# Optimization experiments

Hardware: AMD Instinct MI355X
Metric: run time of the kernel (lower is better)

The kernel has to match this reference:

```python
import jax, jax.numpy as jnp
from jax import lax
import numpy as np

D_MODEL = 1024
BATCH = 8
SEQ = 2048
DEPTH = 4

GRID_W = 64
CTX_LEN = 256
HEAD_DIM = 64
ROPE_THETA = 10000.0
EPS = 1e-6
Q_BLOCK = 128

GLA_HEADS = D_MODEL // 128
GLA_DK = 32
GLA_DV = 64
GLA_RANK = 16
GLA_TAU = 16.0
GLA_CHUNK = 64
GLA_QK_W = GLA_HEADS * GLA_DK
GLA_V_W = GLA_HEADS * GLA_DV
B_HEADS = D_MODEL // 128
B_KV_HEADS = 2
C_HEADS = D_MODEL // HEAD_DIM
C_KV_HEADS = 2
WINDOW = 128
FFN_HIDDEN = -(-8 * D_MODEL // (3 * 256)) * 256

EVEN_WIDTHS = (GLA_QK_W, GLA_QK_W, GLA_V_W, GLA_V_W, GLA_RANK, GLA_RANK,
               B_HEADS * HEAD_DIM, B_KV_HEADS * HEAD_DIM, B_KV_HEADS * HEAD_DIM)
EVEN_IN = sum(EVEN_WIDTHS)
EVEN_MIX = GLA_V_W + B_HEADS * HEAD_DIM
ODD_WIDTHS = (C_HEADS * HEAD_DIM, C_KV_HEADS * HEAD_DIM, C_KV_HEADS * HEAD_DIM)
ODD_IN = sum(ODD_WIDTHS)
ODD_MIX = C_HEADS * HEAD_DIM
N_EVEN = (DEPTH + 1) // 2
N_ODD = DEPTH // 2


def rms_norm(x, g):
    xf = x.astype(jnp.float32)
    y = xf * lax.rsqrt(jnp.mean(xf * xf, axis=-1, keepdims=True) + EPS)
    return y.astype(x.dtype) * g


def modulate(h, shift, scale):
    return h * (1 + scale) + shift


def split_cols(t, widths):
    idx = np.cumsum(np.array(widths))[:-1].tolist()
    return jnp.split(t, idx, axis=-1)


def heads(t, n_heads):
    return t.reshape(t.shape[0], t.shape[1], n_heads, -1)


def rope_tables(n_tokens, dtype):
    rows = n_tokens // GRID_W
    r, cidx = jnp.meshgrid(jnp.arange(rows), jnp.arange(GRID_W), indexing="ij")
    row = r.reshape(-1).astype(jnp.float32)
    col = cidx.reshape(-1).astype(jnp.float32)
    half = HEAD_DIM // 2
    inv = ROPE_THETA ** (-jnp.arange(0, half, 2, dtype=jnp.float32) / half)
    ang_r = row[:, None] * inv[None]
    ang_c = col[:, None] * inv[None]
    ang = jnp.concatenate([ang_r, ang_r, ang_c, ang_c], axis=-1)
    return jnp.cos(ang)[:, None, :].astype(dtype), jnp.sin(ang)[:, None, :].astype(dtype)


def apply_rope(x, cos, sin):
    q = HEAD_DIM // 4
    x0, x1, x2, x3 = x[..., :q], x[..., q:2 * q], x[..., 2 * q:3 * q], x[..., 3 * q:]
    rot = jnp.concatenate([-x1, x0, -x3, x2], axis=-1)
    return x * cos + rot * sin


def gla_chunk_scan(q, k, v, gk, s0):
    bn, L, H, _ = q.shape
    dv = v.shape[-1]
    nc = L // GLA_CHUNK

    def to_chunks(t):
        return t.astype(jnp.float32).reshape(bn, nc, GLA_CHUNK, H, t.shape[-1]).transpose(1, 0, 3, 2, 4)

    lower = jnp.tril(jnp.ones((GLA_CHUNK, GLA_CHUNK), dtype=bool))

    def step(S, inp):
        qc, kc, vc, gc = inp
        b = jnp.cumsum(gc, axis=2)
        o_inter = jnp.einsum("bhik,bhkv->bhiv", qc * jnp.exp(b), S)
        diff = jnp.where(lower[:, :, None], b[:, :, :, None, :] - b[:, :, None, :, :], -jnp.inf)
        A = jnp.einsum("bhik,bhjk,bhijk->bhij", qc, kc, jnp.exp(diff))
        o_intra = jnp.einsum("bhij,bhjv->bhiv", A, vc)
        b_last = b[:, :, -1]
        S = S * jnp.exp(b_last)[..., None] + jnp.einsum(
            "bhjk,bhjv->bhkv", kc * jnp.exp(b_last[:, :, None] - b), vc)
        return S, o_intra + o_inter

    S, o = lax.scan(step, s0, (to_chunks(q), to_chunks(k), to_chunks(v), to_chunks(gk)))
    o = o.transpose(1, 0, 3, 2, 4).reshape(bn, L, H, dv)
    return o, S


def dense_block_attention(q, k, v):
    bn, L, H, D = q.shape
    hkv = k.shape[2]
    nb = L // Q_BLOCK
    qb = q.reshape(bn, nb, Q_BLOCK, hkv, H // hkv, D).transpose(1, 0, 2, 3, 4, 5)
    scale = D ** -0.5

    def one(qblk):
        s = jnp.einsum("bqhgd,bkhd->bhgqk", qblk, k).astype(jnp.float32) * scale
        p = jax.nn.softmax(s, axis=-1).astype(v.dtype)
        return jnp.einsum("bhgqk,bkhd->bqhgd", p, v)

    o = lax.map(one, qb)
    return o.transpose(1, 0, 2, 3, 4, 5).reshape(bn, L, H * D)


def window_sink_attention(q, k, v, kc, vc, sink):
    bn, L, H, D = q.shape
    hkv = k.shape[2]
    g = H // hkv
    nb = L // Q_BLOCK
    band = Q_BLOCK + 2 * WINDOW
    pad = ((0, 0), (WINDOW, WINDOW), (0, 0), (0, 0))
    kp, vp = jnp.pad(k, pad), jnp.pad(v, pad)
    qb = q.reshape(bn, nb, Q_BLOCK, hkv, g, D).transpose(1, 0, 2, 3, 4, 5)
    sink_l = sink.reshape(hkv, g).astype(jnp.float32)
    scale = D ** -0.5
    s_ctx_len = kc.shape[1]

    def one(args):
        n, qblk = args
        start = n * Q_BLOCK
        kb = lax.dynamic_slice_in_dim(kp, start, band, axis=1)
        vb = lax.dynamic_slice_in_dim(vp, start, band, axis=1)
        qpos = start + jnp.arange(Q_BLOCK)
        kpos = start - WINDOW + jnp.arange(band)
        valid = (jnp.abs(qpos[:, None] - kpos[None, :]) <= WINDOW) & (kpos >= 0)[None] & (kpos < L)[None]
        s_loc = jnp.einsum("bqhgd,bkhd->bhgqk", qblk, kb).astype(jnp.float32) * scale
        s_loc = jnp.where(valid, s_loc, -jnp.inf)
        s_ctx = jnp.einsum("bqhgd,bkhd->bhgqk", qblk, kc).astype(jnp.float32) * scale
        s_sink = jnp.broadcast_to(sink_l[None, :, :, None, None], s_loc.shape[:-1] + (1,))
        p = jax.nn.softmax(jnp.concatenate([s_loc, s_ctx, s_sink], axis=-1), axis=-1).astype(v.dtype)
        return (jnp.einsum("bhgqk,bkhd->bqhgd", p[..., :band], vb)
                + jnp.einsum("bhgqk,bkhd->bqhgd", p[..., band:band + s_ctx_len], vc))

    o = lax.map(one, (jnp.arange(nb), qb))
    return o.transpose(1, 0, 2, 3, 4, 5).reshape(bn, L, H * D)


def ctx_sink_attention(q, k, v, sink):
    bn, Lc, H, D = q.shape
    hkv = k.shape[2]
    g = H // hkv
    qg = q.reshape(bn, Lc, hkv, g, D)
    s = jnp.einsum("bqhgd,bkhd->bhgqk", qg, k).astype(jnp.float32) * D ** -0.5
    s_sink = jnp.broadcast_to(sink.reshape(hkv, g).astype(jnp.float32)[None, :, :, None, None], s.shape[:-1] + (1,))
    p = jax.nn.softmax(jnp.concatenate([s, s_sink], axis=-1), axis=-1)[..., :Lc].astype(v.dtype)
    return jnp.einsum("bhgqk,bkhd->bqhgd", p, v).reshape(bn, Lc, H * D)


def even_mixer(hx, hc, w_in, w_out, gk_w, gk_b, gla_g, qn_g, kn_g, cos, sin, with_ctx):
    def project(h):
        gq, gkk, gv, gg, lr_f, lr_b, bq, bk, bv = split_cols(h @ w_in, EVEN_WIDTHS)
        dec_f = jax.nn.log_sigmoid((lr_f @ gk_w[0] + gk_b[0]).astype(jnp.float32)) / GLA_TAU
        dec_b = jax.nn.log_sigmoid((lr_b @ gk_w[1] + gk_b[1]).astype(jnp.float32)) / GLA_TAU
        gla = (heads(gq, GLA_HEADS) * GLA_DK ** -0.5, heads(gkk, GLA_HEADS), heads(gv, GLA_HEADS),
               gg, heads(dec_f, GLA_HEADS), heads(dec_b, GLA_HEADS))
        att = (rms_norm(heads(bq, B_HEADS), qn_g), rms_norm(heads(bk, B_KV_HEADS), kn_g), heads(bv, B_KV_HEADS))
        return gla, att

    (qx, kx, vx, gx, dfx, dbx), (aqx, akx, avx) = project(hx)
    (qc, kc, vc, gc, dfc, dbc), (aqc, akc, avc) = project(hc)

    def flip(t):
        return t[:, ::-1]

    s0 = jnp.zeros((hc.shape[0], GLA_HEADS, GLA_DK, GLA_DV), jnp.float32)
    ocf, s_f = gla_chunk_scan(qc, kc, vc, dfc, s0)
    ocb, s_b = gla_chunk_scan(flip(qc), flip(kc), flip(vc), flip(dbc), s0)
    oxf, _ = gla_chunk_scan(qx, kx, vx, dfx, s_f)
    oxb, _ = gla_chunk_scan(flip(qx), flip(kx), flip(vx), flip(dbx), s_b)

    def gla_out(o, gate):
        o = rms_norm(o.astype(gate.dtype), gla_g) * jax.nn.silu(heads(gate, GLA_HEADS))
        return o.reshape(o.shape[0], o.shape[1], GLA_V_W)

    aqx, akx = apply_rope(aqx, cos, sin), apply_rope(akx, cos, sin)
    k_all = jnp.concatenate([akx, akc], axis=1)
    v_all = jnp.concatenate([avx, avc], axis=1)
    ax = dense_block_attention(aqx, k_all, v_all)
    ox = jnp.concatenate([gla_out(oxf + flip(oxb), gx), ax], axis=-1) @ w_out
    if not with_ctx:
        return ox, None
    ac = dense_block_attention(aqc, akc, avc)
    oc = jnp.concatenate([gla_out(ocf + flip(ocb), gc), ac], axis=-1) @ w_out
    return ox, oc


def odd_mixer(hx, hc, w_in, w_out, sink, cos, sin, with_ctx):
    qx, kx, vx = split_cols(hx @ w_in, ODD_WIDTHS)
    qc, kc, vc = split_cols(hc @ w_in, ODD_WIDTHS)
    qx = apply_rope(heads(qx, C_HEADS), cos, sin)
    kx = apply_rope(heads(kx, C_KV_HEADS), cos, sin)
    vx = heads(vx, C_KV_HEADS)
    qc, kc, vc = heads(qc, C_HEADS), heads(kc, C_KV_HEADS), heads(vc, C_KV_HEADS)
    ox = window_sink_attention(qx, kx, vx, kc, vc, sink) @ w_out
    if not with_ctx:
        return ox, None
    oc = ctx_sink_attention(qc, kc, vc, sink) @ w_out
    return ox, oc


def swiglu(h, w1, w3, w2):
    return (jax.nn.silu(h @ w1) * (h @ w3)) @ w2


def setup_inputs(seed: int = 0) -> dict:
    key = jax.random.key(seed)
    ks = jax.random.split(key, 24)

    def nrm(k, shape, scale):
        return jax.random.normal(k, shape, jnp.float32) * scale

    def gain(k, shape):
        return 1.0 + nrm(k, shape, 0.02)

    D = D_MODEL
    return {
        "x": nrm(ks[0], (BATCH, SEQ, D), 1.0),
        "c": nrm(ks[1], (BATCH, D), 1.0),
        "ctx": nrm(ks[2], (BATCH, CTX_LEN, D), 1.0),
        "c_ctx": nrm(ks[3], (D,), 1.0),
        "ada_w": nrm(ks[4], (DEPTH, D, 6 * D), D ** -0.5),
        "ada_b": nrm(ks[5], (DEPTH, 6 * D), 0.02),
        "norm1_g": gain(ks[6], (DEPTH, D)),
        "norm2_g": gain(ks[7], (DEPTH, D)),
        "ffn_w1": nrm(ks[8], (DEPTH, D, FFN_HIDDEN), D ** -0.5),
        "ffn_w3": nrm(ks[9], (DEPTH, D, FFN_HIDDEN), D ** -0.5),
        "ffn_w2": nrm(ks[10], (DEPTH, FFN_HIDDEN, D), FFN_HIDDEN ** -0.5),
        "mixab_w_in": nrm(ks[11], (N_EVEN, D, EVEN_IN), D ** -0.5),
        "mixab_w_out": nrm(ks[12], (N_EVEN, EVEN_MIX, D), EVEN_MIX ** -0.5),
        "gla_gk_w": nrm(ks[13], (N_EVEN, 2, GLA_RANK, GLA_QK_W), GLA_RANK ** -0.5),
        "gla_gk_b": nrm(ks[14], (N_EVEN, 2, GLA_QK_W), 0.02),
        "gla_norm_g": gain(ks[15], (N_EVEN, GLA_DV)),
        "attn_qnorm_g": gain(ks[16], (N_EVEN, HEAD_DIM)),
        "attn_knorm_g": gain(ks[17], (N_EVEN, HEAD_DIM)),
        "win_w_in": nrm(ks[18], (N_ODD, D, ODD_IN), D ** -0.5),
        "win_w_out": nrm(ks[19], (N_ODD, ODD_MIX, D), ODD_MIX ** -0.5),
        "win_sink": nrm(ks[20], (N_ODD, C_HEADS), 0.5),
        "final_g": gain(ks[21], (D,)),
    }


def reference(x, c, ctx, c_ctx, ada_w, ada_b, norm1_g, norm2_g, ffn_w1, ffn_w3, ffn_w2,
              mixab_w_in, mixab_w_out, gla_gk_w, gla_gk_b, gla_norm_g, attn_qnorm_g, attn_knorm_g,
              win_w_in, win_w_out, win_sink, final_g):
    n_tokens = x.shape[1]
    cos, sin = rope_tables(n_tokens, x.dtype)
    sc = jax.nn.silu(c)
    scc = jax.nn.silu(c_ctx)[None]
    xc = ctx
# ... rest of the reference not shown
```

## Files before the change

### kernel.hip

```cpp
#define DOWN_TWO_PASS 1
#define RESID_VIA_LDS 1
#define MK_PER_PHASE 0
#define KSPLIT_DOWN 4
#include <hip/hip_runtime.h>
#include <hip/hip_bf16.h>
#include <cstdio>
#include <cstdint>
#include <cmath>
namespace cfg {
constexpr int D = 1024, NB = 8, SEQ = 2048, CTX = 256, RB = SEQ + CTX  , M = NB * RB  , FFH = 2816;
constexpr int LDE = 2560  , LDO = 1280, DEPTH = 4;
constexpr float EPS = 1e-6f, LOG2E = 1.4426950408889634f, C2 = 0.125f * 1.4426950408889634f;
constexpr int E_GQ = 0, E_GK = 256, E_GV = 512, E_GG = 1024, E_BQ = 1536, E_BK = 2048, E_BV = 2176, E_LR = 2304;
constexpr int O_Q = 0, O_K = 1024, O_V = 1152;
}
__device__ __forceinline__ int olane() { int l; asm volatile("v_mbcnt_lo_u32_b32 %0, -1, 0\n\tv_mbcnt_hi_u32_b32 %0, -1, %0" : "=v"(l)); return l; }
__device__ __forceinline__ int obid() { int b = blockIdx.x; asm volatile("" : "+s"(b)); return b; }
__device__ __forceinline__ int ogrid() { int g = gridDim.x; asm volatile("" : "+s"(g)); return g; }
namespace xl {
template <int CTRL> __device__ __forceinline__ float dpp_mov(float v) { return __builtin_bit_cast(float, __builtin_amdgcn_update_dpp(0, __builtin_bit_cast(int, v), CTRL, 0xf, 0xf, false)); }
__device__ __forceinline__ float xor1(float v) { return dpp_mov<0xB1>(v); }
__device__ __forceinline__ float xor2(float v) { return dpp_mov<0x4E>(v); }
__device__ __forceinline__ float xor16(float v) { return __builtin_bit_cast(float, __builtin_amdgcn_ds_swizzle(__builtin_bit_cast(int, v), 0x401F)); }
__device__ __forceinline__ float add_xor32(float v) { const unsigned u = __builtin_bit_cast(unsigned, v); auto r = __builtin_amdgcn_permlane32_swap(u, u, false, false); return __builtin_bit_cast(float, (unsigned)r[0]) + __builtin_bit_cast(float, (unsigned)r[1]); }
__device__ __forceinline__ float sum8(float v) { v += xor1(v); v += xor2(v); v += dpp_mov<0x141>(v); return v; }
__device__ __forceinline__ float sum16(float v) { v = sum8(v); v += dpp_mov<0x140>(v); return v; }
__device__ __forceinline__ float sum64(float v) { v = sum16(v);
    const int i = __builtin_bit_cast(int, v);
    return (__builtin_bit_cast(float, __builtin_amdgcn_readlane(i, 0)) + __builtin_bit_cast(float, __builtin_amdgcn_readlane(i, 16))) + (__builtin_bit_cast(float, __builtin_amdgcn_readlane(i, 32)) + __builtin_bit_cast(float, __builtin_amdgcn_readlane(i, 48))); }
}
namespace fwpost { struct Ctx; __device__ __forceinline__ void run(const Ctx& c, int pm, int pn, int tid); }
namespace pg8 {
// ... 164 lines not shown
    StaticOrder so; int mode; int G, c, R, rem, sp, npairs, skew, lead, a; int i_lo = 0, i_hi = 0x7fffffff;
    __device__ void init(int mode_, int N, int G_, int c_, int K, int max_sp = 1, int skew_ = 0) {
        mode = mode_; so.init((mode_ == 0 ? 72 : (mode_ == 1 ? 64 : 8)) * BM, N, G_, c_); G = G_; c = c_; npairs = K / (2 * BK); skew = skew_;
        R = (so.nwg + G - 1) / G; rem = so.nwg - (R - 1) * G; sp = rem < G ? G / rem : 1; if (sp > max_sp) sp = max_sp; if (sp > npairs) sp = npairs; if (sp < 2) sp = 1;
        a = R; lead = 0; if (skew > 0) { const int left = so.nwg - a * (G - skew); lead = left > 0 ? (left + skew - 1) / skew : 0; sp = 1; }
#ifdef NO_KSPLIT
        sp = 1;
#endif
    }
    __device__ __forceinline__ bool next(int i_, Unit& u) const {
        const int i = i_ + i_lo; if (i >= i_hi) return false;
        u.kt0 = 0; u.nkt = 2 * npairs; u.sp = 1; u.sl = 0; u.ul = 0; u.ord = i; u.rl = 0;
        if (skew > 0) {
            long L;
            if (c >= skew) { if (i >= a) return false; L = (long)i * (G - skew) + (c - skew); if (L >= (long)a * (G - skew)) return false; }
            else { if (i >= lead) return false; L = (long)a * (G - skew) + (long)c * lead + i; }
            if (!so.at(L, u)) return false;
        } else if (i < R - 1 || sp == 1) { if (!so.next(i, u)) return false; }
        else { if (i > R - 1 || c >= rem * sp) return false;
            const int sl = c / rem, ul = c - sl * rem; if (!so.at((long)(R - 1) * G + ul, u)) return false;
            const int base = npairs / sp, extra = npairs - base * sp;
            u.sp = sp; u.sl = sl; u.ul = ul; u.kt0 = 2 * (sl * base + (sl < extra ? sl : extra)); u.nkt = 2 * (base + (sl < extra ? 1 : 0)); }
        if (mode == 1) u.pm += u.pm >> 3; else if (mode == 2) u.pm = 9 * u.pm + 8;
        return true; }
    __device__ __forceinline__ void a_ready(const Unit&) const {}
    __device__ __forceinline__ void done(const Unit&) const {}
};
__device__ __forceinline__ void st_sc1(float* p, const f32x4 v) { asm volatile("global_store_dwordx4 %0, %1, off sc1\n\ts_nop 1" :: "v"(p), "v"(v) : "memory"); }
template <class Epi, int SP> __device__ __forceinline__ void split_reduce(const Unit& u, const Epi& E, const float* s0, int tid) {
    const int r0 = (256 * u.sl) / SP, r1 = (256 * (u.sl + 1)) / SP; constexpr int CW = Epi::SLAB_W / 4;
    for (int idx = tid; idx < (r1 - r0) * CW; idx += 512) {
        const int row = r0 + idx / CW, c = (idx % CW) * 4; const float* p = s0 + (size_t)row * 256 + c;
        f32x4 a = (f32x4){0.f, 0.f, 0.f, 0.f}, b = (f32x4){0.f, 0.f, 0.f, 0.f};
#pragma unroll
        for (int s = 0; s < SP; ++s) { a += *(const f32x4*)(p + (size_t)s * 65536); if (Epi::PAIR) b += *(const f32x4*)(p + (size_t)s * 65536 + 128); }
        E.slab(u, row, c, a, b);
    }
}
template <class Epi> __device__ __forceinline__ void split_epilogue(const f32x4 (&acc)[2][2][4][2], const Unit& u, const Epi& E, const Gemm& g, int tid, int wr, int wc, int fr, int fq) {
    float* s0 = g.slab + (size_t)u.ul * u.sp * 65536; float* my = s0 + (size_t)u.sl * 65536;
#pragma unroll
    for (int ai = 0; ai < 2; ++ai)
#pragma unroll
        for (int m = 0; m < 4; ++m) { float* rp = my + (size_t)(ai * HALF + wr * 64 + m * 16 + fr) * 256 + wc * 32;
#pragma unroll
            for (int bj = 0; bj < 2; ++bj)
#pragma unroll
                for (int n = 0; n < 2; ++n) st_sc1(rp + bj * HALF + (Epi::PERM ? 8 * fq + 4 * n : 16 * n + 4 * fq), acc[ai][bj][m][n]); }
    asm volatile("s_waitcnt vmcnt(0)" ::: "memory");
    __syncthreads();
    if (tid == 0) {
        unsigned* cw = g.cnt + 16 * u.ul;
        __hip_atomic_fetch_add(cw, 1u, __ATOMIC_RELAXED, __HIP_MEMORY_SCOPE_AGENT);
        unsigned spin = 0;
        while (__hip_atomic_load(cw, __ATOMIC_RELAXED, __HIP_MEMORY_SCOPE_AGENT) < (unsigned)u.sp) { __builtin_amdgcn_s_sleep(2); if (++spin > (1u << 22)) break; }
        __builtin_amdgcn_fence(__ATOMIC_ACQUIRE, "agent");
        asm volatile("s_waitcnt vmcnt(0)" ::: "memory");
    }
    __syncthreads();
    switch (u.sp) {
        case 2: split_reduce<Epi, 2>(u, E, s0, tid); break; case 3: split_reduce<Epi, 3>(u, E, s0, tid); break; case 4: split_reduce<Epi, 4>(u, E, s0, tid); break; case 5: split_reduce<Epi, 5>(u, E, s0, tid); break;
        case 6: split_reduce<Epi, 6>(u, E, s0, tid); break; case 7: split_reduce<Epi, 7>(u, E, s0, tid); break; default: split_reduce<Epi, 8>(u, E, s0, tid); break; }
}
template <class Epi, class Sched, bool ALIGN_EPI = false, bool SP2 = false>
__device__ __forceinline__ void gemm_phase(PG8_LAS unsigned char* lds, const Gemm g, const Sched& S, const Epi& E, const int tid) {
    const int wid = __builtin_amdgcn_readfirstlane(tid >> 6), lane = tid & 63, wr = wid >> 2, wc = wid & 3, fr = lane & 15, fq = lane >> 4;
    const int K = g.K;
    unsigned voffA[2], voffB[2];
#pragma unroll
    for (int i = 0; i < 2; ++i) { int R, C; stage_rc(tid * 16 + i * 8192, R, C); const int Rb = Epi::PERM ? ((R & ~31) + perm32(R & 31)) : R;
        voffA[i] = (unsigned)(R * K + C) * 2u; voffB[i] = (unsigned)(Rb * K + C) * 2u; }
    unsigned voffR[2]; { const int frl = wid * 2 + (lane >> 5), Lc = (lane & 31) ^ frl; voffR[0] = (unsigned)(frl * 2048 + Lc * 16); voffR[1] = (unsigned)((frl + 64) * 2048 + Lc * 16); }
    static_assert(!Epi::RESID_LDS || SP2, "the residual staging is written for the SP2 loop");
    const size_t kstep = (size_t)(BK * 2);
    const size_t hstep = (size_t)HALF * K * 2;
    const size_t tstep = 2 * hstep;
    const unsigned ldsw = (unsigned)wid * 1024u;
    const int aoff = lds_byte(wr * 64 + fr, fq * 8), boff = lds_byte(wc * 32 + fr, fq * 8);
#define PG8_SA(b, h) (((b) * 2 + (h)) * HTB)
#define PG8_SB(b, h) ((4 + (b) * 2 + (h)) * HTB)
#define PG8_STAGE(bufoff, gbase, voff) do { _Pragma("unroll") for (int _i = 0; _i < 2; ++_i) \
// ... 373 lines not shown
__device__ __forceinline__ float bf2f(unsigned short v) { return __builtin_bit_cast(float, (unsigned)v << 16); }
__device__ __forceinline__ unsigned short f2bf(float f) { unsigned u = __builtin_bit_cast(unsigned, f); return (unsigned short)((u + 0x7fffu + ((u >> 16) & 1u)) >> 16); }
__device__ __forceinline__ unsigned pk2(float lo, float hi) { return (unsigned)f2bf(lo) | ((unsigned)f2bf(hi) << 16); }
__device__ __forceinline__ int crow(int r, int hi) { return (r & 3) + 8 * (r >> 2) + 4 * hi; }
__device__ __forceinline__ s16x4 vtr(const GLAS char* p) { return __builtin_bit_cast(s16x4, __builtin_amdgcn_ds_read_tr16_b64_v4i16((GLAS v4i16_t*)p)); }
#define GLA_MFMA(a, b, c) __builtin_amdgcn_mfma_f32_32x32x16_bf16(a, b, c, 0, 0, 0)
#define GLA_LDSWAIT() asm volatile("s_waitcnt lgkmcnt(0)" ::: "memory")

struct Ctx {
    const bf16* P;
    float* DEC;
    const float* LR; const float* gkw; const float* gkb;
    size_t mbase;
    int h, bh;
    bf16* US; bf16* SB; float* DD;
    bf16* MIX; const float* gg;
};

template <int CTRL, int ROWMASK> __device__ __forceinline__ float dpp_add(float v) {
    return v + __builtin_bit_cast(float, __builtin_amdgcn_update_dpp(0, __builtin_bit_cast(int, v), CTRL, ROWMASK, 0xf, false)); }
__device__ __forceinline__ float scan64(float v) {
    v = dpp_add<0x111, 0xf>(v); v = dpp_add<0x112, 0xf>(v); v = dpp_add<0x114, 0xf>(v); v = dpp_add<0x118, 0xf>(v);
    v = dpp_add<0x142, 0xa>(v); v = dpp_add<0x143, 0xc>(v); return v; }
__device__ __forceinline__ float sum32(float v) {
    v = dpp_add<0xB1, 0xf>(v); v = dpp_add<0x4E, 0xf>(v); v = dpp_add<0x141, 0xf>(v); v = dpp_add<0x140, 0xf>(v); return v + xl::xor16(v); }
__device__ __forceinline__ void load_g(const float* gp, float (&g)[32]) {
#pragma unroll
    for (int j = 0; j < 8; ++j) { const f32x4 v = *(const f32x4*)(gp + 4 * j); g[4 * j] = v[0]; g[4 * j + 1] = v[1]; g[4 * j + 2] = v[2]; g[4 * j + 3] = v[3]; } }
__device__ __forceinline__ void load_row32(const bf16* p, float (&x)[32]) {
#pragma unroll
    for (int j = 0; j < 4; ++j) { const u32x4 w = *(const u32x4*)(p + 8 * j);
#pragma unroll
        for (int q = 0; q < 4; ++q) { x[8 * j + 2 * q] = __builtin_bit_cast(float, w[q] << 16); x[8 * j + 2 * q + 1] = __builtin_bit_cast(float, w[q] & 0xffff0000u); } } }
__device__ __forceinline__ void load_vtile(const bf16* vp  , GLAS char* vt, int lane) {
#pragma unroll
    for (int p = 0; p < 8; ++p) {
        const u32x4 v = *(const u32x4*)(vp + (size_t)(16 * (p & 3) + (lane >> 2)) * LD + (p >> 2) * 32 + (lane & 3) * 8);
        *(GLAS u32x4*)(vt + p * 1024 + lane * 16) = v;
    }
}
template <int DIR> __device__ __forceinline__ void stage_a(const Ctx& X, int c, GLAS char* wl, int lane_in) {
    int lane = lane_in; asm volatile("" : "+v"(lane));
    const int r32 = lane & 31, hi = lane >> 5;
    GLAS char* khT = wl; GLAS char* vt = wl + 32 * KH_STRIDE;
    const size_t row = X.mbase + 64 * c + lane;
    float g[32], kk[32];
    load_row32(X.P + (size_t)(64 * c + lane) * LD + cfg::E_GK + X.h * 32, kk);
    {
        GLAS float* wsl = (GLAS float*)(wl + 32 * KH_STRIDE + 8192);
        { const int r = lane >> 2, q = (lane & 3) * 8; const float* src = X.gkw + (size_t)(DIR * 16 + r) * 256 + X.h * 32 + q;
          *(GLAS f32x4*)(wsl + r * 32 + q) = *(const f32x4*)src; *(GLAS f32x4*)(wsl + r * 32 + q + 4) = *(const f32x4*)(src + 4);
          if (lane < 8) *(GLAS f32x4*)(wsl + 512 + lane * 4) = *(const f32x4*)(X.gkb + DIR * 256 + X.h * 32 + lane * 4); }
        float lr[16];
#pragma unroll
        for (int j = 0; j < 4; ++j) { const f32x4 v = *(const f32x4*)(X.LR + row * 32 + DIR * 16 + 4 * j); lr[4 * j] = v[0]; lr[4 * j + 1] = v[1]; lr[4 * j + 2] = v[2]; lr[4 * j + 3] = v[3]; }
        GLA_LDSWAIT();
#pragma unroll
        for (int k4 = 0; k4 < 8; ++k4) {
            f32x4 x = *(const GLAS f32x4*)(wsl + 512 + 4 * k4);
#pragma unroll
            for (int r = 0; r < 16; ++r) x += lr[r] * *(const GLAS f32x4*)(wsl + r * 32 + 4 * k4);
#pragma unroll
            for (int q = 0; q < 4; ++q) g[4 * k4 + q] = (fminf(x[q], 0.f) - __logf(1.f + __expf(-fabsf(x[q])))) * (1.f / 16.f);
            *(f32x4*)(X.DEC + ((size_t)DIR * M + row) * 256 + X.h * 32 + 4 * k4) = (f32x4){g[4 * k4], g[4 * k4 + 1], g[4 * k4 + 2], g[4 * k4 + 3]};
        }
    }
    load_vtile(X.P + (size_t)(64 * c) * LD + cfg::E_GV + X.h * 64, vt, lane);
    const size_t slot = ((size_t)(X.bh * 2 + DIR) * 36 + c);
    float dd[32];
#pragma unroll
    for (int i = 0; i < 32; ++i) {
        const float b = scan64(g[i]);
        const float T = __builtin_bit_cast(float, __builtin_amdgcn_readlane(__builtin_bit_cast(int, b), 63));
        const float w = ex(DIR == 0 ? T - b : b - g[i]);
        dd[i] = ex(T);
        *(GLAS unsigned short*)(khT + i * KH_STRIDE + lane * 2) = f2bf(kk[i] * w);
    }
    if (lane == 0) {
#pragma unroll
        for (int j = 0; j < 8; ++j) *(f32x4*)(X.DD + slot * 32 + 4 * j) = (f32x4){dd[4 * j], dd[4 * j + 1], dd[4 * j + 2], dd[4 * j + 3]};
    }
    GLA_LDSWAIT();
    f32x16 u0 = f32x16{}, u1 = f32x16{};
    const GLAS char* vb = vt + ((lane >> 4) & 1) * 32 + (lane & 3) * 8 + (8 * hi + ((lane & 15) >> 2)) * 64;
#pragma unroll
    for (int s = 0; s < 4; ++s) {
        const bf16x8 a = *(const GLAS bf16x8*)(khT + r32 * KH_STRIDE + (16 * s + 8 * hi) * 2);
        const s16x4 l0 = vtr(vb + s * 1024), h0 = vtr(vb + s * 1024 + 256), l1 = vtr(vb + 4096 + s * 1024), h1 = vtr(vb + 4096 + s * 1024 + 256);
        u0 = GLA_MFMA(a, ((bf16x8){l0[0], l0[1], l0[2], l0[3], h0[0], h0[1], h0[2], h0[3]}), u0);
        u1 = GLA_MFMA(a, ((bf16x8){l1[0], l1[1], l1[2], l1[3], h1[0], h1[1], h1[2], h1[3]}), u1);
    }
    bf16* up = X.US + slot * 2048;
#pragma unroll
    for (int g4 = 0; g4 < 4; ++g4) {
        *(u32x2*)(up + (r32) * 32 + 8 * g4 + 4 * hi) = (u32x2){pk2(u0[4 * g4], u0[4 * g4 + 1]), pk2(u0[4 * g4 + 2], u0[4 * g4 + 3])};
        *(u32x2*)(up + (r32 + 32) * 32 + 8 * g4 + 4 * hi) = (u32x2){pk2(u1[4 * g4], u1[4 * g4 + 1]), pk2(u1[4 * g4 + 2], u1[4 * g4 + 3])};
    }
    GLA_LDSWAIT();
}
constexpr int C_KT = 0, C_QT = 64 * KT_STRIDE, C_VT = 128 * KT_STRIDE, C_WAVE = C_VT + 8192;
__device__ __forceinline__ void unpack_row32(const u32x4 (&w4)[4], float (&x)[32]) {
#pragma unroll
    for (int j = 0; j < 4; ++j)
#pragma unroll
        for (int q = 0; q < 4; ++q) { x[8 * j + 2 * q] = __builtin_bit_cast(float, w4[j][q] << 16); x[8 * j + 2 * q + 1] = __builtin_bit_cast(float, w4[j][q] & 0xffff0000u); } }
template <int DIR, bool PF> __device__ __forceinline__ void stage_c_dir(const Ctx& X, int c, GLAS char* wl, int lane_in, f32x16 (&o)[2][2], float (&g)[32], const u32x4 (&kraw)[4], const u32x4 (&qraw)[4], const float* gnp, float (&gn)[32]) {
    int lane = lane_in; asm volatile("" : "+v"(lane));
    const int r32 = lane & 31, hi = lane >> 5;
    GLAS char* kt = wl + C_KT; GLAS char* qt = wl + C_QT; GLAS char* vt = wl + C_VT;
    {
        float x[32];
        unpack_row32(kraw, x);
#pragma unroll
        for (int i = 0; i < 32; ++i) {
            float b = scan64(g[i]);
            if (DIR == 1) { const float T = __builtin_bit_cast(float, __builtin_amdgcn_readlane(__builtin_bit_cast(int, b), 63)); b = T - b + g[i]; }
            const float e = ex(b);
            x[i] *= __builtin_amdgcn_rcpf(e);
            g[i] = e * QS;
        }
#pragma unroll
        for (int j = 0; j < 4; ++j) *(GLAS u32x4*)(kt + lane * KT_STRIDE + 16 * j) = (u32x4){pk2(x[8 * j], x[8 * j + 1]), pk2(x[8 * j + 2], x[8 * j + 3]), pk2(x[8 * j + 4], x[8 * j + 5]), pk2(x[8 * j + 6], x[8 * j + 7])};
        unpack_row32(qraw, x);
#pragma unroll
        for (int j = 0; j < 4; ++j) *(GLAS u32x4*)(qt + lane * KT_STRIDE + 16 * j) = (u32x4){pk2(x[8 * j] * g[8 * j], x[8 * j + 1] * g[8 * j + 1]), pk2(x[8 * j + 2] * g[8 * j + 2], x[8 * j + 3] * g[8 * j + 3]),
                                                                                           pk2(x[8 * j + 4] * g[8 * j + 4], x[8 * j + 5] * g[8 * j + 5]), pk2(x[8 * j + 6] * g[8 * j + 6], x[8 * j + 7] * g[8 * j + 7])};
    }
    if (PF) load_g(gnp, gn);
    GLA_LDSWAIT();
    const bf16* sp = X.SB + ((size_t)(X.bh * 2 + DIR) * 36 + c) * 2048;
    bf16x8 sf[2][2];
#pragma unroll
    for (int s = 0; s < 2; ++s) { sf[s][0] = *(const bf16x8*)(sp + (r32) * 32 + 16 * s + 8 * hi); sf[s][1] = *(const bf16x8*)(sp + (r32 + 32) * 32 + 16 * s + 8 * hi); }
    const GLAS char* vb = vt + ((lane >> 4) & 1) * 32 + (lane & 3) * 8 + (4 * hi + ((lane & 15) >> 2)) * 64;
#pragma unroll
    for (int qh = 0; qh < 2; ++qh) {
        constexpr bool dummy = false; (void)dummy;
        const bool use0 = !(DIR == 1 && qh == 1), use1 = !(DIR == 0 && qh == 0);
        f32x16 p0 = f32x16{}, p1 = f32x16{};
        bf16x8 bq[2];
#pragma unroll
        for (int s = 0; s < 2; ++s) {
            bq[s] = *(const GLAS bf16x8*)(qt + (32 * qh + r32) * KT_STRIDE + (16 * s + 8 * hi) * 2);
            if (use0) { const bf16x8 a0 = *(const GLAS bf16x8*)(kt + r32 * KT_STRIDE + (16 * s + 8 * hi) * 2); p0 = GLA_MFMA(a0, bq[s], p0); }
            if (use1) { const bf16x8 a1 = *(const GLAS bf16x8*)(kt + (32 + r32) * KT_STRIDE + (16 * s + 8 * hi) * 2); p1 = GLA_MFMA(a1, bq[s], p1); }
        }
        const int iq = 32 * qh + r32;
#pragma unroll
        for (int r = 0; r < 16; ++r) { const int j0 = crow(r, hi), j1 = 32 + j0;
            if (DIR == 0) { if (use0 && j0 > iq) p0[r] = 0.f; if (use1 && j1 > iq) p1[r] = 0.f; } else { if (use0 && j0 < iq) p0[r] = 0.f; if (use1 && j1 < iq) p1[r] = 0.f; } }
#pragma unroll
        for (int ks = 0; ks < 4; ++ks) {
            if ((ks < 2) ? !use0 : !use1) continue;
            const f32x16& p = (ks < 2) ? p0 : p1; const int r0 = (ks & 1) * 8;
            const u32x4 pw = (u32x4){pk2(p[r0], p[r0 + 1]), pk2(p[r0 + 2], p[r0 + 3]), pk2(p[r0 + 4], p[r0 + 5]), pk2(p[r0 + 6], p[r0 + 7])};
            const bf16x8 pa = __builtin_bit_cast(bf16x8, pw);
            const s16x4 l0 = vtr(vb + ks * 1024), h0 = vtr(vb + ks * 1024 + 512), l1 = vtr(vb + 4096 + ks * 1024), h1 = vtr(vb + 4096 + ks * 1024 + 512);
            o[qh][0] = GLA_MFMA(pa, ((bf16x8){l0[0], l0[1], l0[2], l0[3], h0[0], h0[1], h0[2], h0[3]}), o[qh][0]);
            o[qh][1] = GLA_MFMA(pa, ((bf16x8){l1[0], l1[1], l1[2], l1[3], h1[0], h1[1], h1[2], h1[3]}), o[qh][1]);
        }
#pragma unroll
        for (int s = 0; s < 2; ++s) { o[qh][0] = GLA_MFMA(bq[s], sf[s][0], o[qh][0]); o[qh][1] = GLA_MFMA(bq[s], sf[s][1], o[qh][1]); }
    }
    GLA_LDSWAIT();
}
__device__ __forceinline__ void stage_c(const Ctx& X, int c, GLAS char* wl, int lane_in) {
    int lane = lane_in; asm volatile("" : "+v"(lane));
    f32x16 o[2][2]; o[0][0] = f32x16{}; o[0][1] = f32x16{}; o[1][0] = f32x16{}; o[1][1] = f32x16{};
    float g0[32], g1[32]; u32x4 kraw[4], qraw[4];
    { const size_t row = X.mbase + 64 * c + lane; const bf16* pr = X.P + (size_t)(64 * c + lane) * LD + X.h * 32;
      load_g(X.DEC + ((size_t)0 * M + row) * 256 + X.h * 32, g0);
#pragma unroll
      for (int j = 0; j < 4; ++j) { kraw[j] = *(const u32x4*)(pr + cfg::E_GK + 8 * j); qraw[j] = *(const u32x4*)(pr + cfg::E_GQ + 8 * j); } }
    load_vtile(X.P + (size_t)(64 * c) * LD + cfg::E_GV + X.h * 64, wl + C_VT, lane);
    stage_c_dir<0, true>(X, c, wl, lane, o, g0, kraw, qraw, X.DEC + ((size_t)1 * M + X.mbase + 64 * c + lane) * 256 + X.h * 32, g1);
    stage_c_dir<1, false>(X, c, wl, lane, o, g1, kraw, qraw, nullptr, g0);
    asm volatile("" : "+v"(lane));
    const int r32 = lane & 31, hi = lane >> 5;
    const float gn0 = X.gg[r32], gn1 = X.gg[r32 + 32];
    GLAS char* stg = wl;
#pragma unroll
    for (int qh = 0; qh < 2; ++qh)
#pragma unroll
        for (int r = 0; r < 16; ++r) {
            const float ss = sum32(o[qh][0][r] * o[qh][0][r] + o[qh][1][r] * o[qh][1][r]);
            const float rs = __builtin_amdgcn_rsqf(ss * (1.f / 64.f) + cfg::EPS);
            GLAS char* rp = stg + (32 * qh + crow(r, hi)) * KH_STRIDE + r32 * 2;
            *(GLAS unsigned short*)rp = f2bf(o[qh][0][r] * rs * gn0); *(GLAS unsigned short*)(rp + 64) = f2bf(o[qh][1][r] * rs * gn1);
        }
    GLA_LDSWAIT();
    const bf16* gp = X.P + (size_t)(64 * c + lane) * LD + cfg::E_GG + X.h * 64; bf16* mp = X.MIX + (X.mbase + 64 * c + lane) * 1024 + X.h * 64;
    u32x4 gv[8];
#pragma unroll
    for (int j = 0; j < 8; ++j) gv[j] = *(const u32x4*)(gp + 8 * j);
#pragma unroll
    for (int j = 0; j < 8; ++j) {
        const u32x4 ov = *(const GLAS u32x4*)(stg + lane * KH_STRIDE + 16 * j); u32x4 res;
#pragma unroll
        for (int q = 0; q < 4; ++q) {
            const float a0 = __builtin_bit_cast(float, gv[j][q] << 16), a1 = __builtin_bit_cast(float, gv[j][q] & 0xffff0000u);
            const float v0 = __builtin_bit_cast(float, ov[q] << 16), v1 = __builtin_bit_cast(float, ov[q] & 0xffff0000u);
            res[q] = pk2(v0 * (a0 * __builtin_amdgcn_rcpf(1.f + ex(-a0))), v1 * (a1 * __builtin_amdgcn_rcpf(1.f + ex(-a1))));
        }
        *(u32x4*)(mp + 8 * j) = res;
    }
    GLA_LDSWAIT();
}
__device__ __forceinline__ Ctx ctx_of(const Ctx& B0, int bh) { Ctx X = B0; const int b = bh >> 3; X.h = bh & 7; X.bh = bh; X.mbase = (size_t)b * cfg::RB; X.P = B0.P + (size_t)b * cfg::RB * LD; return X; }
// ... 189 lines not shown
#pragma unroll
            for (int k = 0; k < 32; ++k)
#pragma unroll
                for (int j = 0; j < 9; ++j) acc[j] += sc[j * 1024 + wave * 128 + k0 + k] * wv[k]; }
#pragma unroll
        for (int j = 0; j < 9; ++j) part[(wave * 9 + j) * 64 + lane] = acc[j];
        __syncthreads();
        for (int o = tid; o < 576; o += 512) { const int j = o >> 6, c = o & 63; float s = 0.f;
#pragma unroll
            for (int w8 = 0; w8 < 8; ++w8) s += part[(w8 * 9 + j) * 64 + c];
            mod[((size_t)l * 9 + j) * 6144 + cg * 64 + c] = s + A->in[I_ADAB][l * 6144 + cg * 64 + c]; }
        __syncthreads();
    }
}
__device__ __forceinline__ void p0_item(const float* W, int Nsrc, int srccol, int k0, bf16* WT, int K, int dstrow, LAS float* scr, int lane) {
    if (srccol >= 0) {
        float v[32]; const float* wp = W + (size_t)(k0 + (lane >> 5)) * Nsrc + srccol + (lane & 31);
#pragma unroll
        for (int i = 0; i < 32; ++i) v[i] = __builtin_nontemporal_load(wp + (size_t)(2 * i) * Nsrc);
#pragma unroll
        for (int i = 0; i < 32; ++i) scr[(2 * i + (lane >> 5)) * 33 + (lane & 31)] = v[i];
    } else {
#pragma unroll 8
        for (int i = 0; i < 32; ++i) { const int kk = 2 * i + (lane >> 5); scr[kk * 33 + (lane & 31)] = 0.f; }
    }
    LDS_WAIT(); asm volatile("" ::: "memory");
    const int c = lane & 7;
#pragma unroll
    for (int j = 0; j < 4; ++j) { const int n = (lane >> 3) + 8 * j; const LAS float* s = scr + (8 * c) * 33 + n;
        v4u o; o.x = pk2(s[0 * 33], s[1 * 33]); o.y = pk2(s[2 * 33], s[3 * 33]); o.z = pk2(s[4 * 33], s[5 * 33]); o.w = pk2(s[6 * 33], s[7 * 33]);
        *(GAS v4u*)(WT + (size_t)(dstrow + n) * K + k0 + 8 * c) = o; }
    LDS_WAIT(); asm volatile("" ::: "memory");
}
__device__ __forceinline__ void conv_layer(ArgP A, int l, LAS unsigned char* lds, int wslot, int nslots, int lane, int wave) {
    LAS float* scr = (LAS float*)(lds + wave * 16384);
    constexpr int IT_E = 16 * 80, IT_O = 16 * 40, IT_OUT = 16 * 32, IT_13 = 16 * 176, IT_2 = 44 * 32;
    const int odd = l & 1, i = l >> 1;
    const int it_in = odd ? IT_O : IT_E, total = it_in + IT_OUT + IT_13 + IT_2; const size_t w_in_b = odd ? W_IN_O : W_IN_E;
    bf16* wl = (bf16*)(A->ws + WS_W + w_layer_off(l));
    for (int it = wslot; it < total; it += nslots) {
        int r = it;
        if (r < it_in) {
            const int nblk = odd ? 40 : 80, kb = r / nblk, nb = r % nblk, d0 = 32 * nb;
            if (odd) p0_item(A->in[I_OIN] + (size_t)i * D * LDO, LDO, d0, 64 * kb, wl, D, d0, scr, lane);
            else { const int sc = d0 < 1536 ? d0 : (d0 < 2304 ? d0 + 32 : (d0 == 2304 ? 1536 : -1)); p0_item(A->in[I_EIN] + (size_t)i * D * 2336, 2336, sc, 64 * kb, wl, D, d0, scr, lane); }
            continue; }
        r -= it_in;
        if (r < IT_OUT) { const int kb = r / 32, nb = r % 32; p0_item((odd ? A->in[I_OOUT] : A->in[I_EOUT]) + (size_t)i * D * D, D, 32 * nb, 64 * kb, (bf16*)((unsigned char*)wl + w_in_b), D, 32 * nb, scr, lane); continue; }
        r -= IT_OUT;
        if (r < IT_13) { const int kb = r / 176, nb = r % 176, d0 = 32 * nb, tile = d0 >> 8, within = d0 & 255;
            const float* src = (within < 128 ? A->in[I_W1] : A->in[I_W3]) + (size_t)l * D * FFH;
            p0_item(src, FFH, 128 * tile + (within & 127), 64 * kb, (bf16*)((unsigned char*)wl + w_in_b + W_OUT), D, d0, scr, lane); continue; }
        r -= IT_13;
        { const int kb = r / 32, nb = r % 32; p0_item(A->in[I_W2] + (size_t)l * FFH * D, D, 32 * nb, 64 * kb, (bf16*)((unsigned char*)wl + w_in_b + W_OUT + W_13), FFH, 32 * nb, scr, lane); }
    }
}
__device__ __forceinline__ void p0_tab(ArgP A, int tid) {
    float2* tab = (float2*)(A->ws + WS_TAB);
    for (int e = tid; e < 1024; e += 512) {
        const int p = e >> 4, i = e & 15;
        const float inv = __builtin_amdgcn_exp2f(-(float)(2 * i) * (1.f / 32.f) * 13.287712379549449f);
        const float x = (float)p * inv;
        const float q = __builtin_rintf(x * 0.63661977236758f);
        float r = __builtin_fmaf(-q, 1.5703125f, x); r = __builtin_fmaf(-q, 4.837512969970703125e-4f, r); r = __builtin_fmaf(-q, 7.549789954891882e-8f, r);
        const int qi = ((int)q) & 3; const float r2 = r * r;
        const float s = r + r * r2 * (-1.6666654611e-1f + r2 * (8.3321608736e-3f + r2 * (-1.9515295891e-4f)));
        const float c = 1.f - 0.5f * r2 + r2 * r2 * (4.166664568298827e-2f + r2 * (-1.388731625493765e-3f + r2 * 2.443315711809948e-5f));
        float cs, sn;
        if (qi == 0) { cs = c; sn = s; } else if (qi == 1) { cs = -s; sn = c; } else if (qi == 2) { cs = -c; sn = -s; } else { cs = s; sn = -c; }
        tab[e] = make_float2(cs, sn);
    }
}

// ... 202 lines not shown
#define REPEAT_OK(ph) true
#else
#define REPEAT_OK(ph) ((ph) == 0 || (ph) == N_PHASES - 1 || (((((ph) - 1) / PH_PER_LAYER) & 1) == REPEAT_PARITY))
#endif
#ifndef KSPLIT_DOWN
#define KSPLIT_DOWN 8
#endif
__global__ void __launch_bounds__(NWAVES * 64, 2) fwd(Args A_) {
    extern __shared__ __attribute__((aligned(16))) unsigned char lds[];
    LAS unsigned char* ldsl = (LAS unsigned char*)lds;
    volatile LAS unsigned* MISC = (volatile LAS unsigned*)(ldsl + MISC_OFF);
    for (int u = threadIdx.x; u < (LDS_BYTES - GLA_LDS_BYTES) / 4; u += NWAVES * 64) ((LAS unsigned*)(ldsl + GLA_LDS_BYTES))[u] = 0u;
    __syncthreads();
    const int wave_s = __builtin_amdgcn_readfirstlane(threadIdx.x >> 6);
    const int ph_lo = A_.ph_lo, ph_hi = A_.ph_hi;
    gu32* ctl = (gu32*)(A_.ws + WS_CTL);
    XcdBarrier bar; bar.bar = (unsigned*)(ctl + CW_BAR); bar.x = 0; bar.st = nullptr;
    const bool multi = (ph_hi - ph_lo) > 1;
    if (multi) bar = xcd_barrier_post((unsigned*)(ctl + CW_BAR), MISC + 8);
    int rep_ = 0;
#pragma nounroll
    for (int ph = ph_lo; ph < ph_hi; ++ph) {
        if (!phase_active(ph)) continue;
        ArgP A = (ArgP)__builtin_amdgcn_kernarg_segment_ptr(); asm volatile("" : "+s"(A));
        const int lane = olane(), wave = wave_s, tid = wave * 64 + lane;
        const int G = ogrid(), bx = obid(), vcu = (G % 8 == 0) ? (bx % 8) * (G / 8) + bx / 8 : bx;
        const int gw = vcu * NWAVES + wave, NGW = G * NWAVES;
        if (ph == 0) {
#ifndef NO_P0M
            p0_mods(A, ldsl, 0, 1, vcu, G, tid, lane, wave);
#endif
            __syncthreads();
#ifndef NO_P0W
            conv_layer(A, 0, ldsl, gw, NGW, lane, wave);
#endif
#ifndef NO_P0T
            if (vcu == G - 1) p0_tab(A, tid);
#endif
        } else if (ph == N_PHASES - 1) {
            final_phase(A, gw, NGW, lane);
        } else {
            const int l = (ph - 1) / PH_PER_LAYER, s = (ph - 1) - l * PH_PER_LAYER, i = l >> 1; const bool odd = l & 1, with_ctx = l < DEPTH - 1;
            unsigned char* wl = A->ws + WS_W + w_layer_off(l); const size_t w_in_b = odd ? W_IN_O : W_IN_E;
            const float* mod = (const float*)(A->ws + WS_MOD) + (size_t)l * 9 * 6144;
            if (s == S_NORM1) { cb_layer(A, 0, ldsl, gw, NGW, tid, lane); xg_phase(A, gw, NGW, lane); }
            else if (s == S_G1) {
                pg8::Gemm g{(const pg8::bf16_t*)(A->ws + WS_HN), (const pg8::bf16_t*)wl, M, odd ? LDO : LDE, D, (float*)(A->ws + WS_SLAB), (unsigned*)(A->ws + WS_CTL) + CW_SPLIT + (4 * l + 0) * 2048};
                pg8::RowSched S; S.init(0, odd ? LDO : LDE, G, bx, D);
                rtab_build(S, (const float*)(A->ws + WS_SQ), (LAS float*)(ldsl + RTAB_OFF), tid);
                const fwpost::Ctx pc{(unsigned short*)(A->ws + WS_PROJ), odd ? LDO : LDE, odd ? 0 : 1, A->in[I_QNG] + i * 64, A->in[I_KNG] + i * 64, (const float2*)(A->ws + WS_TAB), (const float*)(A->ws + WS_LR),
                                     (float*)(A->ws + WS_DEC), A->in[I_GKW] + (size_t)i * 2 * 16 * 256, A->in[I_GKB] + (size_t)i * 512};
                pg8::EpiProj E{(pg8::bf16_t*)(A->ws + WS_PROJ), odd ? LDO : LDE, (float*)(A->ws + WS_LR), odd ? -1 : 9, (const LAS float*)(ldsl + RTAB_OFF), (const float*)(A->ws + WS_CB), LDE, &pc, odd ? 4 : 8, odd ? 4 : 8};
#ifndef NO_G1
                pg8::gemm_phase<pg8::EpiProj, pg8::RowSched, true, true>(ldsl, g, S, E, tid);
#endif
            }
            else if (s == S_GLAA) { gla::phase_a(gla_base(A, i), (__attribute__((address_space(3))) char*)ldsl, gw, NGW, wave, lane); }
            else if (s == S_GLAC) { gla::phase_c(gla_base(A, i), (__attribute__((address_space(3))) char*)ldsl, gw, NGW, wave, lane); }
            else if (s == S_MIX) { if (odd) mixer_odd(A, l, with_ctx, (char*)lds, MISC, tid, rep_, vcu, G); else mixer_even(A, l, ldsl, (char*)lds, MISC, tid, rep_); }
            else {
                const bool do_resid = s == S_G2 || s == S_G4 || (s == S_G3 && with_ctx && rep_ == 0), do_up = s == S_G3 || s == S_G3B;
                {
                    const bool down = s == S_G4; const int rows = s == S_G2 ? 1 : (s == S_G3 ? 2 : (with_ctx ? 0 : 1));
                    int t_ = tid; asm volatile("" : "+v"(t_));
                    if (do_resid) {
                        int busy_ = 0;
#pragma nounroll
// ... 15 lines not shown
                        const bool emit = !(down && l + 1 == DEPTH); const int nl = down ? l + 1 : l;
                        const bool last = down && l + 1 == DEPTH;
                        pg8::bf16_t* XB = (pg8::bf16_t*)A->out; pg8::bf16_t* XM = (pg8::bf16_t*)(A->ws + WS_XMID);
                        pg8::bf16_t* xo = last ? (pg8::bf16_t*)(A->ws + WS_HN) : (down ? XB : XM);
#ifdef REPEAT_MASK
                        if (dry_) xo = (pg8::bf16_t*)(A->ws + WS_SLAB);
#endif
                        pg8::EpiResid E{down ? XM : XB, xo, mod + (down ? 5 : 2) * D,
                                        emit, (pg8::bf16_t*)(A->ws + WS_HN), (float*)(A->ws + WS_SQ), (down ? A->in[I_N1G] : A->in[I_N2G]) + (size_t)(emit ? nl : 0) * D,
                                        (const float*)(A->ws + WS_MOD) + (size_t)(emit ? nl : 0) * 9 * 6144 + (down ? 1 : 4) * D, ldsl};
#ifndef NO_G2
                        pg8::gemm_phase<pg8::EpiResid, pg8::RowSched, true, true>(ldsl, g, S, E, tp_);
#endif
                        }
                        if (down && l + 1 < DEPTH && rep_ == 0) {
                            const int busy = busy_;
                            const bool all = busy >= G || busy == 0, mine = all || bx >= busy;
                            const int ln2 = olane();
                            cb_layer(A, l + 1, ldsl, mine ? (all ? gw : (bx - busy) * NWAVES + wave) : -1, all ? NGW : (G - busy) * NWAVES, wave * 64 + ln2, ln2);
                        }
                    }
                }
                {
                    const int rows = s == S_G3 ? 1 : 2, skew = (s == S_G3 && with_ctx) ? 32 : 0;
                    int t_ = tid; asm volatile("" : "+v"(t_));
                    if (do_up) {
                        pg8::Gemm g{(const pg8::bf16_t*)(A->ws + WS_HN), (const pg8::bf16_t*)(wl + w_in_b + W_OUT), M, 2 * FFH, D, (float*)(A->ws + WS_SLAB), (unsigned*)(A->ws + WS_CTL) + CW_SPLIT + (4 * l + 2) * 2048};
                        pg8::RowSched S; S.init(rows, 2 * FFH, G, bx, D, 1, skew);
                        rtab_build(S, (const float*)(A->ws + WS_SQ), (LAS float*)(ldsl + RTAB_OFF), t_);
                        pg8::EpiSwiglu E{(pg8::bf16_t*)(A->ws + WS_H), FFH, (const LAS float*)(ldsl + RTAB_OFF), (const float*)(A->ws + WS_CB) + (size_t)9 * LDE, 2 * FFH};
#ifndef NO_G3
                        pg8::gemm_phase<pg8::EpiSwiglu, pg8::RowSched, true, true>(ldsl, g, S, E, t_);
#endif
                        if (s == S_G3 && skew > 0 && l + 1 < DEPTH && rep_ == 0 && bx < skew) { const int ln2 = olane(); p0_mods(A, ldsl, l + 1, 1, bx, skew, wave * 64 + ln2, ln2, wave); }
                        if (s == S_G3B && rep_ == 0) {
                            const int busy = S.so.nwg < G ? S.so.nwg : G;
                            const int ln2 = olane();
                            if (busy >= G) conv_layer(A, l + 1, ldsl, gw, NGW, ln2, wave); else if (bx >= busy) conv_layer(A, l + 1, ldsl, (bx - busy) * NWAVES + wave, (G - busy) * NWAVES, ln2, wave);
                        }
                    }
                }
            }
        }
#ifdef REPEAT_BAR
        if (ph + 1 < ph_hi) xcd_barrier(bar, tid == 0);
#endif
#ifdef REPEAT_MASK
        { const int s_ = (ph == 0) ? 12 : (ph == N_PHASES - 1 ? 13 : ((ph - 1) % PH_PER_LAYER)); if (((REPEAT_MASK >> s_) & 1) && rep_ < REPEAT_N && REPEAT_OK(ph)) { ++rep_; --ph; xcd_barrier(bar, tid == 0); continue; } rep_ = 0; }
#endif
        if (ph + 1 < ph_hi) xcd_barrier(bar, tid == 0);
    }
}

inline int grid_size() {
    static int grid = 0;
    if (grid == 0) {
        int dev = 0, cus = 0, per_cu = 0;
        if (hipGetDevice(&dev) != hipSuccess || hipDeviceGetAttribute(&cus, hipDeviceAttributeMultiprocessorCount, dev) != hipSuccess) { grid = -1; return grid; }
        if (hipFuncSetAttribute((const void*)fwd, hipFuncAttributeMaxDynamicSharedMemorySize, LDS_BYTES) != hipSuccess) { grid = -1; return grid; }
        if (hipOccupancyMaxActiveBlocksPerMultiprocessor(&per_cu, (const void*)fwd, NWAVES * 64, LDS_BYTES) != hipSuccess || per_cu < 1) per_cu = 1;
        (void)hipGetLastError();
        grid = cus;
    }
    return grid;
}
inline void launch_phases(hipStream_t st, const Args& a0, int lo, int hi) { Args a = a0; a.ph_lo = lo; a.ph_hi = hi; hipLaunchKernelGGL(fwd, dim3(grid_size()), dim3(NWAVES * 64), LDS_BYTES, st, a); }
inline Args make_args(void* const* d_in, void* d_out, void* d_ws) { Args a{}; for (int i = 0; i < 22; ++i) a.in[i] = (const float*)d_in[i]; a.out = (float*)d_out; a.ws = (unsigned char*)d_ws; return a; }
// ... 15 lines not shown
```

Baseline: 2.451 ms.

## Store split-K slabs and GLA decay in bf16, defer layer-0 down weight conversion

Three independent changes are switched on by default. Split-K partial-sum slabs are written and reduced as bf16 instead of fp32, and the GLA log-decay buffer is stored in bf16, which halves the global traffic for both. Conversion of the layer-0 down-projection weights moves out of phase 0 and into the idle skew blocks during the layer-0 G3 phase, to shorten the critical phase-0 path. The bf16 storage lowers precision of the split-K accumulation and the decay values, which could affect accuracy.

```diff
diff --git a/kernel.hip b/kernel.hip
--- a/kernel.hip
+++ b/kernel.hip
@@ -1,3 +1,6 @@
+#define P0_DEFER 1
+#define DEC_BF16 1
+#define SLAB_BF16 1
 #define DOWN_TWO_PASS 1
 #define RESID_VIA_LDS 1
 #define MK_PER_PHASE 0
@@ -228,8 +231,16 @@
     for (int idx = tid; idx < (r1 - r0) * CW; idx += 512) {
         const int row = r0 + idx / CW, c = (idx % CW) * 4; const float* p = s0 + (size_t)row * 256 + c;
         f32x4 a = (f32x4){0.f, 0.f, 0.f, 0.f}, b = (f32x4){0.f, 0.f, 0.f, 0.f};
+#ifdef SLAB_BF16
+        { const unsigned short* p16 = (const unsigned short*)s0 + (size_t)row * 256 + c;
+#pragma unroll
+          for (int s = 0; s < SP; ++s) { typedef unsigned u2_t __attribute__((ext_vector_type(2))); const u2_t w = *(const u2_t*)(p16 + (size_t)s * 65536);
+              a += (f32x4){__builtin_bit_cast(float, w[0] << 16), __builtin_bit_cast(float, w[0] & 0xffff0000u), __builtin_bit_cast(float, w[1] << 16), __builtin_bit_cast(float, w[1] & 0xffff0000u)}; } }
+        (void)p;
+#else
 #pragma unroll
         for (int s = 0; s < SP; ++s) { a += *(const f32x4*)(p + (size_t)s * 65536); if (Epi::PAIR) b += *(const f32x4*)(p + (size_t)s * 65536 + 128); }
+#endif
         E.slab(u, row, c, a, b);
     }
 }
@@ -239,10 +250,18 @@
     for (int ai = 0; ai < 2; ++ai)
 #pragma unroll
         for (int m = 0; m < 4; ++m) { float* rp = my + (size_t)(ai * HALF + wr * 64 + m * 16 + fr) * 256 + wc * 32;
+#ifdef SLAB_BF16
+            static_assert(Epi::PERM && !Epi::PAIR, "bf16 slabs: 8 consecutive columns per lane");
+            unsigned short* rp16 = (unsigned short*)s0 + (size_t)u.sl * 65536 + (size_t)(ai * HALF + wr * 64 + m * 16 + fr) * 256 + wc * 32; (void)rp;
+#pragma unroll
+            for (int bj = 0; bj < 2; ++bj) { const f32x4 v0 = acc[ai][bj][m][0], v1 = acc[ai][bj][m][1]; u32x4 w; w.x = cvt_pk_bf16(v0[0], v0[1]); w.y = cvt_pk_bf16(v0[2], v0[3]); w.z = cvt_pk_bf16(v1[0], v1[1]); w.w = cvt_pk_bf16(v1[2], v1[3]);
+                st_sc1((float*)(rp16 + bj * HALF + 8 * fq), __builtin_bit_cast(f32x4, w)); } }
+#else
 #pragma unroll
             for (int bj = 0; bj < 2; ++bj)
 #pragma unroll
                 for (int n = 0; n < 2; ++n) st_sc1(rp + bj * HALF + (Epi::PERM ? 8 * fq + 4 * n : 16 * n + 4 * fq), acc[ai][bj][m][n]); }
+#endif
     asm volatile("s_waitcnt vmcnt(0)" ::: "memory");
     __syncthreads();
     if (tid == 0) {
@@ -682,6 +701,12 @@
     for (int j = 0; j < 4; ++j) { const u32x4 w = *(const u32x4*)(p + 8 * j);
 #pragma unroll
         for (int q = 0; q < 4; ++q) { x[8 * j + 2 * q] = __builtin_bit_cast(float, w[q] << 16); x[8 * j + 2 * q + 1] = __builtin_bit_cast(float, w[q] & 0xffff0000u); } } }
+#ifdef DEC_BF16
+typedef bf16 dec_t;
+__device__ __forceinline__ void load_g(const bf16* gp, float (&g)[32]) { load_row32(gp, g); }
+#else
+typedef float dec_t;
+#endif
 __device__ __forceinline__ void load_vtile(const bf16* vp  , GLAS char* vt, int lane) {
 #pragma unroll
     for (int p = 0; p < 8; ++p) {
@@ -712,7 +737,11 @@
             for (int r = 0; r < 16; ++r) x += lr[r] * *(const GLAS f32x4*)(wsl + r * 32 + 4 * k4);
 #pragma unroll
             for (int q = 0; q < 4; ++q) g[4 * k4 + q] = (fminf(x[q], 0.f) - __logf(1.f + __expf(-fabsf(x[q])))) * (1.f / 16.f);
+#ifdef DEC_BF16
+            *(u32x2*)((dec_t*)X.DEC + ((size_t)DIR * M + row) * 256 + X.h * 32 + 4 * k4) = (u32x2){pk2(g[4 * k4], g[4 * k4 + 1]), pk2(g[4 * k4 + 2], g[4 * k4 + 3])};
+#else
             *(f32x4*)(X.DEC + ((size_t)DIR * M + row) * 256 + X.h * 32 + 4 * k4) = (f32x4){g[4 * k4], g[4 * k4 + 1], g[4 * k4 + 2], g[4 * k4 + 3]};
+#endif
         }
     }
     load_vtile(X.P + (size_t)(64 * c) * LD + cfg::E_GV + X.h * 64, vt, lane);
@@ -754,7 +783,7 @@
     for (int j = 0; j < 4; ++j)
 #pragma unroll
         for (int q = 0; q < 4; ++q) { x[8 * j + 2 * q] = __builtin_bit_cast(float, w4[j][q] << 16); x[8 * j + 2 * q + 1] = __builtin_bit_cast(float, w4[j][q] & 0xffff0000u); } }
-template <int DIR, bool PF> __device__ __forceinline__ void stage_c_dir(const Ctx& X, int c, GLAS char* wl, int lane_in, f32x16 (&o)[2][2], float (&g)[32], const u32x4 (&kraw)[4], const u32x4 (&qraw)[4], const float* gnp, float (&gn)[32]) {
+template <int DIR, bool PF> __device__ __forceinline__ void stage_c_dir(const Ctx& X, int c, GLAS char* wl, int lane_in, f32x16 (&o)[2][2], float (&g)[32], const u32x4 (&kraw)[4], const u32x4 (&qraw)[4], const dec_t* gnp, float (&gn)[32]) {
     int lane = lane_in; asm volatile("" : "+v"(lane));
     const int r32 = lane & 31, hi = lane >> 5;
     GLAS char* kt = wl + C_KT; GLAS char* qt = wl + C_QT; GLAS char* vt = wl + C_VT;
@@ -819,11 +848,11 @@
     f32x16 o[2][2]; o[0][0] = f32x16{}; o[0][1] = f32x16{}; o[1][0] = f32x16{}; o[1][1] = f32x16{};
     float g0[32], g1[32]; u32x4 kraw[4], qraw[4];
     { const size_t row = X.mbase + 64 * c + lane; const bf16* pr = X.P + (size_t)(64 * c + lane) * LD + X.h * 32;
-      load_g(X.DEC + ((size_t)0 * M + row) * 256 + X.h * 32, g0);
+      load_g((const dec_t*)X.DEC + ((size_t)0 * M + row) * 256 + X.h * 32, g0);
 #pragma unroll
       for (int j = 0; j < 4; ++j) { kraw[j] = *(const u32x4*)(pr + cfg::E_GK + 8 * j); qraw[j] = *(const u32x4*)(pr + cfg::E_GQ + 8 * j); } }
     load_vtile(X.P + (size_t)(64 * c) * LD + cfg::E_GV + X.h * 64, wl + C_VT, lane);
-    stage_c_dir<0, true>(X, c, wl, lane, o, g0, kraw, qraw, X.DEC + ((size_t)1 * M + X.mbase + 64 * c + lane) * 256 + X.h * 32, g1);
+    stage_c_dir<0, true>(X, c, wl, lane, o, g0, kraw, qraw, (const dec_t*)X.DEC + ((size_t)1 * M + X.mbase + 64 * c + lane) * 256 + X.h * 32, g1);
     stage_c_dir<1, false>(X, c, wl, lane, o, g1, kraw, qraw, nullptr, g0);
     asm volatile("" : "+v"(lane));
     const int r32 = lane & 31, hi = lane >> 5;
@@ -1079,13 +1108,14 @@
         *(GAS v4u*)(WT + (size_t)(dstrow + n) * K + k0 + 8 * c) = o; }
     LDS_WAIT(); asm volatile("" ::: "memory");
 }
-__device__ __forceinline__ void conv_layer(ArgP A, int l, LAS unsigned char* lds, int wslot, int nslots, int lane, int wave) {
+__device__ __forceinline__ void conv_layer(ArgP A, int l, LAS unsigned char* lds, int wslot, int nslots, int lane, int wave, int part = 0) {
     LAS float* scr = (LAS float*)(lds + wave * 16384);
     constexpr int IT_E = 16 * 80, IT_O = 16 * 40, IT_OUT = 16 * 32, IT_13 = 16 * 176, IT_2 = 44 * 32;
     const int odd = l & 1, i = l >> 1;
     const int it_in = odd ? IT_O : IT_E, total = it_in + IT_OUT + IT_13 + IT_2; const size_t w_in_b = odd ? W_IN_O : W_IN_E;
     bf16* wl = (bf16*)(A->ws + WS_W + w_layer_off(l));
-    for (int it = wslot; it < total; it += nslots) {
+    const int it_lo = part == 3 ? it_in + IT_OUT + IT_13 : 0, it_hi = part == 1 ? it_in + IT_OUT + IT_13 : total;
+    for (int it = it_lo + wslot; it < it_hi; it += nslots) {
         int r = it;
         if (r < it_in) {
             const int nblk = odd ? 40 : 80, kb = r / nblk, nb = r % nblk, d0 = 32 * nb;
@@ -1354,7 +1384,11 @@
 #endif
             __syncthreads();
 #ifndef NO_P0W
+#ifdef P0_DEFER
+            conv_layer(A, 0, ldsl, gw, NGW, lane, wave, 1);
+#else
             conv_layer(A, 0, ldsl, gw, NGW, lane, wave);
+#endif
 #endif
 #ifndef NO_P0T
             if (vcu == G - 1) p0_tab(A, tid);
@@ -1436,7 +1470,11 @@
 #ifndef NO_G3
                         pg8::gemm_phase<pg8::EpiSwiglu, pg8::RowSched, true, true>(ldsl, g, S, E, t_);
 #endif
-                        if (s == S_G3 && skew > 0 && l + 1 < DEPTH && rep_ == 0 && bx < skew) { const int ln2 = olane(); p0_mods(A, ldsl, l + 1, 1, bx, skew, wave * 64 + ln2, ln2, wave); }
+                        if (s == S_G3 && skew > 0 && l + 1 < DEPTH && rep_ == 0 && bx < skew) { const int ln2 = olane(); p0_mods(A, ldsl, l + 1, 1, bx, skew, wave * 64 + ln2, ln2, wave);
+#ifdef P0_DEFER
+                            if (l == 0) { __syncthreads(); conv_layer(A, 0, ldsl, bx * NWAVES + wave, skew * NWAVES, ln2, wave, 3); }
+#endif
+                        }
                         if (s == S_G3B && rep_ == 0) {
                             const int busy = S.so.nwg < G ? S.so.nwg : G;
                             const int ln2 = olane();
```

Result: faster. 2.377 ms (-3.0%).
